# Performance work log

Hardware: AMD Instinct MI355X
Metric: run time of the kernel (lower is better)

## Reference

```python
import math
import jax
import jax.numpy as jnp
from jax import lax

D_MODEL = 1024
BATCH = 1
SEQ = 16384
DEPTH = 4

N_BRANCHES = 4
A_HEADS = 4
A_HEAD_DIM = 64
A_WIDTH = A_HEADS * A_HEAD_DIM
A_CHUNK = 64
B_PAIRS = ((128, 1), (512, 4), (2048, 16))
B_GROUPS = len(B_PAIRS)
B_HEADS = 4
B_HEAD_DIM = 64
B_WIDTH = B_HEADS * B_HEAD_DIM
B_QKV_WIDTH = B_GROUPS * B_WIDTH
C_HEADS = 4
C_HEAD_DIM = 64
C_WIDTH = C_HEADS * C_HEAD_DIM
C_CONV = 5
C_CHUNK = 64
D_Q_HEADS = 8
D_KV_HEADS = 2
D_HEAD_DIM = 64
D_Q_WIDTH = D_Q_HEADS * D_HEAD_DIM
D_KV_WIDTH = D_KV_HEADS * D_HEAD_DIM
D_WINDOW = 128
D_BLOCK = 128
ROPE_THETA = 10000.0
D_FF = 2816
N_EXPERTS = 8
TOP_K = 2
D_FF_EXPERT = 1408
MOE_BLOCK = 128
N_DENSE = (DEPTH + 1) // 2
N_MOE = DEPTH // 2
DEEPNORM_ALPHA = (2 * DEPTH) ** 0.25
DEEPNORM_BETA = (8 * DEPTH) ** -0.25
LN_EPS = 1e-5

IN_SEGMENTS = (
    ('gates', N_BRANCHES * D_MODEL),
    ('a_q', A_WIDTH), ('a_k', A_WIDTH), ('a_v', A_WIDTH), ('a_o', A_WIDTH),
    ('a_if', 2 * 2 * A_HEADS),
    ('b_q', B_QKV_WIDTH), ('b_k', B_QKV_WIDTH), ('b_v', B_QKV_WIDTH),
    ('c_qkv', 3 * C_WIDTH), ('c_gate', C_WIDTH), ('c_beta', 2 * C_HEADS), ('c_decay', 2 * C_HEADS),
    ('d_q', D_Q_WIDTH), ('d_k', D_KV_WIDTH), ('d_v', D_KV_WIDTH),
)
N_IN = sum(size for _, size in IN_SEGMENTS)


F32 = jnp.float32


def split_columns(proj):
    parts = {}
    off = 0
    for name, size in IN_SEGMENTS:
        parts[name] = proj[..., off:off + size]
        off += size
    return parts


def layer_norm(x, w, b):
    xf = x.astype(F32)
    mu = xf.mean(-1, keepdims=True)
    var = jnp.square(xf - mu).mean(-1, keepdims=True)
    return ((xf - mu) * lax.rsqrt(var + LN_EPS) * w.astype(F32) + b.astype(F32)).astype(x.dtype)


def rope_tables(seq_len, dim):
    inv_freq = ROPE_THETA ** (-jnp.arange(0, dim, 2, dtype=F32) / dim)
    ang = jnp.arange(seq_len, dtype=F32)[:, None] * inv_freq[None, :]
    return jnp.cos(ang), jnp.sin(ang)


def apply_rope(t, cos, sin):
    t = t.astype(F32)
    half = t.shape[-1] // 2
    t1, t2 = t[..., :half], t[..., half:]
    c = cos[None, :, None, :]
    s = sin[None, :, None, :]
    return jnp.concatenate([t1 * c - t2 * s, t2 * c + t1 * s], axis=-1)


def banded_attention(q, k, v, half_window, block, sink=None):
    Bn, T, Hq, Dh = q.shape
    Hkv = k.shape[2]
    G = Hq // Hkv
    nb = -(-T // block)
    Tp = nb * block
    pad = Tp - T
    qb = jnp.pad(q.astype(F32), ((0, 0), (0, pad), (0, 0), (0, 0))).reshape(Bn, nb, block, Hkv, G, Dh)
    kp = jnp.pad(k.astype(F32), ((0, 0), (block, pad + block), (0, 0), (0, 0))).reshape(Bn, nb + 2, block, Hkv, Dh)
    vp = jnp.pad(v.astype(F32), ((0, 0), (block, pad + block), (0, 0), (0, 0))).reshape(Bn, nb + 2, block, Hkv, Dh)
    kw = jnp.concatenate([kp[:, :-2], kp[:, 1:-1], kp[:, 2:]], axis=2)
    vw = jnp.concatenate([vp[:, :-2], vp[:, 1:-1], vp[:, 2:]], axis=2)
    qpos = jnp.arange(Tp).reshape(nb, block)
    kpos = (jnp.arange(nb)[:, None] - 1) * block + jnp.arange(3 * block)[None, :]
    valid = ((jnp.abs(qpos[:, :, None] - kpos[:, None, :]) <= half_window)
             & (kpos[:, None, :] >= 0) & (kpos[:, None, :] < T))
    s = jnp.einsum('bnqhgd,bnkhd->bnhgqk', qb, kw) * (Dh ** -0.5)
    s = jnp.where(valid[None, :, None, None], s, -jnp.inf)
    m = s.max(-1)
    if sink is not None:
        sink_b = sink.astype(F32).reshape(Hkv, G)[None, None, :, :, None]
        m = jnp.maximum(m, sink_b)
    p = jnp.exp(s - m[..., None])
    l = p.sum(-1)
    if sink is not None:
        l = l + jnp.exp(sink_b - m)
    acc = jnp.einsum('bnhgqk,bnkhd->bnqhgd', p, vw).reshape(Bn, Tp, Hq, Dh)[:, :T]
    m = m.transpose(0, 1, 4, 2, 3).reshape(Bn, Tp, Hq)[:, :T]
    l = l.transpose(0, 1, 4, 2, 3).reshape(Bn, Tp, Hq)[:, :T]
    return acc, m, l


def dilated_attention(q, k, v, window, dilation):
    Bn, S = q.shape[0], q.shape[1]
    half = window // (2 * dilation)
    sub = S // dilation

    def to_strided(t):
        rest = t.shape[2:]
        return t.reshape((Bn, sub, dilation) + rest).swapaxes(1, 2).reshape((Bn * dilation, sub) + rest)

    def from_strided(t):
        rest = t.shape[2:]
        return t.reshape((Bn, dilation, sub) + rest).swapaxes(1, 2).reshape((Bn, S) + rest)

    acc, m, l = banded_attention(to_strided(q), to_strided(k), to_strided(v), half, half)
    return from_strided(acc), from_strided(m), from_strided(l)


def mlstm_chunkwise(q, k, v, i_pre, log_f):
    Bn, H, S, Dh = q.shape
    L = A_CHUNK
    N = S // L
    q = q.reshape(Bn, H, N, L, Dh)
    k = k.reshape(Bn, H, N, L, Dh)
    v = v.reshape(Bn, H, N, L, Dh)
    ig = i_pre.reshape(Bn, H, N, L)
    b = jnp.cumsum(log_f.reshape(Bn, H, N, L), axis=-1)
    causal = jnp.tril(jnp.ones((L, L), bool))
    d_log = jnp.where(causal, b[..., :, None] - b[..., None, :] + ig[..., None, :], -jnp.inf)
    m_intra = d_log.max(-1)
    w_qk = jnp.exp(d_log - m_intra[..., None]) * jnp.einsum('bhntd,bhnsd->bhnts', q, k)
    intra_num = jnp.einsum('bhnts,bhnsd->bhntd', w_qk, v)
    intra_den = w_qk.sum(-1)
    b_last = b[..., -1]
    s_log = b_last[..., None] - b + ig
    m_chunk = s_log.max(-1)
    s_w = jnp.exp(s_log - m_chunk[..., None])
    c_chunk = jnp.einsum('bhnsd,bhnse->bhnde', k * s_w[..., None], v)
    n_chunk = jnp.einsum('bhns,bhnsd->bhnd', s_w, k)

    def step(carry, inp):
        c, n, m = carry
        bl, mc, cc, nc = inp
        m_new = jnp.maximum(bl + m, mc)
        dec = jnp.exp(bl + m - m_new)
        gain = jnp.exp(mc - m_new)
        c_new = dec[..., None, None] * c + gain[..., None, None] * cc
        n_new = dec[..., None] * n + gain[..., None] * nc
        return (c_new, n_new, m_new), (c, n, m)

    init = (jnp.zeros((Bn, H, Dh, Dh), F32), jnp.zeros((Bn, H, Dh), F32), jnp.zeros((Bn, H), F32))
    xs = (jnp.moveaxis(b_last, 2, 0), jnp.moveaxis(m_chunk, 2, 0),
          jnp.moveaxis(c_chunk, 2, 0), jnp.moveaxis(n_chunk, 2, 0))
    _, (c_prev, n_prev, m_prev) = lax.scan(step, init, xs)
    c_prev = jnp.moveaxis(c_prev, 0, 2)
    n_prev = jnp.moveaxis(n_prev, 0, 2)
    m_prev = jnp.moveaxis(m_prev, 0, 2)
    inter_log = b + m_prev[..., None]
    m_t = jnp.maximum(inter_log, m_intra)
    a_inter = jnp.exp(inter_log - m_t)
    a_intra = jnp.exp(m_intra - m_t)
    num = (a_inter[..., None] * jnp.einsum('bhntd,bhnde->bhnte', q, c_prev)
           + a_intra[..., None] * intra_num)
    den = a_inter * jnp.einsum('bhntd,bhnd->bhnt', q, n_prev) + a_intra * intra_den
    h = num / jnp.maximum(jnp.abs(den), jnp.exp(-m_t))[..., None]
    return h.reshape(Bn, H, S, Dh)


def gated_delta_chunkwise(q, k, v, beta, g):
    Bn, H, S, Dk = q.shape
    Dv = v.shape[-1]
    L = C_CHUNK
    N = S // L
    q = q.reshape(Bn, H, N, L, Dk)
    k = k.reshape(Bn, H, N, L, Dk)
    v = v.reshape(Bn, H, N, L, Dv)
    beta = beta.reshape(Bn, H, N, L)
    gc = jnp.cumsum(g.reshape(Bn, H, N, L), axis=-1)
    incl = jnp.tril(jnp.ones((L, L), bool))
    strict = jnp.tril(jnp.ones((L, L), bool), -1)
    decay = jnp.exp(jnp.where(incl, gc[..., :, None] - gc[..., None, :], -jnp.inf))
    k_beta = k * beta[..., None]
    a_strict = jnp.where(strict, jnp.einsum('bhnid,bhnjd->bhnij', k_beta, k) * decay, 0.0)
    rhs = jnp.concatenate([v * beta[..., None], k_beta * jnp.exp(gc)[..., None]], axis=-1)
    sol = lax.linalg.triangular_solve(a_strict, rhs, left_side=True, lower=True, unit_diagonal=True)
    u, w = sol[..., :Dv], sol[..., Dv:]
    attn = jnp.where(incl, jnp.einsum('bhnid,bhnjd->bhnij', q, k) * decay, 0.0)
    g_last = gc[..., -1]
    k_dec = k * jnp.exp(g_last[..., None] - gc)[..., None]

    def step(state, inp):
        u_n, w_n, kd_n, dl_n = inp
        v_new = u_n - jnp.einsum('bhld,bhde->bhle', w_n, state)
        new_state = dl_n[..., None, None] * state + jnp.einsum('bhld,bhle->bhde', kd_n, v_new)
        return new_state, (state, v_new)

    init = jnp.zeros((Bn, H, Dk, Dv), F32)
    xs = (jnp.moveaxis(u, 2, 0), jnp.moveaxis(w, 2, 0), jnp.moveaxis(k_dec, 2, 0),
          jnp.moveaxis(jnp.exp(g_last), 2, 0))
    _, (s_prev, v_new) = lax.scan(step, init, xs)
    s_prev = jnp.moveaxis(s_prev, 0, 2)
    v_new = jnp.moveaxis(v_new, 0, 2)
    o = (jnp.einsum('bhnld,bhnde->bhnle', q * jnp.exp(gc)[..., None], s_prev)
         + jnp.einsum('bhnij,bhnje->bhnie', attn, v_new))
    return o.reshape(Bn, H, S, Dv)


def flip_seq(t):
    return jnp.flip(t, axis=2)


def mlstm_branch(p, gate_bias, norm_w):
    Bn, S, _ = p['a_q'].shape
    to_heads = lambda t: t.astype(F32).reshape(Bn, S, A_HEADS, A_HEAD_DIM).transpose(0, 2, 1, 3)
    q = to_heads(p['a_q'])
    k = to_heads(p['a_k']) * (A_HEAD_DIM ** -0.5)
    v = to_heads(p['a_v'])
    gp = p['a_if'].astype(F32).reshape(Bn, S, 2, 2, A_HEADS) + gate_bias.astype(F32)
    gp = gp.transpose(2, 3, 0, 4, 1)
# ... rest of the reference not shown
```

## Files before the change

kernel.hip:

```cpp
#include <hip/hip_runtime.h>
#include <hip/hip_cooperative_groups.h>
#include <cstdio>
namespace cg = cooperative_groups;

typedef _Float16 h16;
typedef h16 h8v __attribute__((ext_vector_type(8)));
typedef h16 h4v __attribute__((ext_vector_type(4)));
typedef float f4v __attribute__((ext_vector_type(4)));
typedef float f16v __attribute__((ext_vector_type(16)));
typedef unsigned int u4v __attribute__((ext_vector_type(4)));
#define DI __device__ __forceinline__

constexpr int SEQ = 16384, DM = 1024, NIN = 9248, NSM = 5120;
constexpr int LDH = 72;
constexpr float ALPHA = 1.6817928305074290f;
constexpr int NSLOT = 33792;
constexpr int MLD = 68;

constexpr size_t OFF_X16 = 0;
constexpr size_t OFF_WSM = OFF_X16 + (size_t)SEQ * DM * 2;
constexpr size_t OFF_WG = OFF_WSM + (size_t)NSM * 1024 * 2;
constexpr size_t OFF_WBR = OFF_WG + (size_t)4096 * 1024 * 2;
constexpr size_t OFF_WOUT = OFF_WBR + (size_t)1280 * 1024 * 2;
constexpr size_t OFF_WFF = OFF_WOUT + (size_t)1024 * 1024 * 2;
constexpr size_t OFF_PS = OFF_WFF + (size_t)69206016;
constexpr size_t OFF_PSCAL = OFF_PS + (size_t)SEQ * NSM * 2;
constexpr size_t OFF_Y = OFF_PSCAL + (size_t)SEQ * 32 * 4;
constexpr size_t OFF_MERGED = OFF_Y + (size_t)SEQ * 1280 * 2;
constexpr size_t OFF_ROPE = OFF_MERGED + (size_t)SEQ * DM * 2;
constexpr size_t OFF_SCA = OFF_ROPE + (size_t)SEQ * 32 * 4 * 2;
constexpr size_t OFF_SCAS = OFF_SCA + (size_t)2048 * 4160 * 4;
// ... 6 lines not shown
constexpr size_t OFF_CVN = OFF_CS + (size_t)2048 * 4096 * 2;
constexpr size_t OFF_OB = OFF_CVN + (size_t)2048 * 4096 * 2;
constexpr size_t OFF_MLB = OFF_OB + (size_t)3 * SEQ * 256 * 2;
constexpr size_t OFF_MOE = OFF_MLB + (size_t)3 * SEQ * 4 * 2 * 4;
constexpr size_t MOE_CNT = OFF_MOE;
constexpr size_t MOE_TE = MOE_CNT + 256;
constexpr size_t MOE_TP = MOE_TE + 32768 * 4;
constexpr size_t MOE_TG = MOE_TP + 32768 * 4;
constexpr size_t MOE_TS = MOE_TG + 32768 * 4;
constexpr size_t MOE_ST = MOE_TS + 32768 * 4;
constexpr size_t MOE_SG = MOE_ST + (size_t)NSLOT * 4;
constexpr size_t OFF_BAR = (MOE_SG + (size_t)NSLOT * 4 + 255) & ~(size_t)255;
constexpr size_t WS_END = OFF_BAR + 16384;
constexpr size_t OFF_GATES = OFF_PS;
constexpr size_t OFF_H = OFF_PS;
constexpr size_t OFF_YB = OFF_PS + (size_t)NSLOT * 1408 * 2;

struct Params {
  const float* x; const float* w_in; const float* a_gate_bias; const float* a_norm_w; const float* c_conv_w;
  const float* c_a_log; const float* c_dt_bias; const float* c_norm_w; const float* d_sink;
  const float* w_br_a; const float* w_br_b; const float* w_br_c; const float* w_br_d; const float* w_out;
  const float* ln1_w; const float* ln1_b; const float* ln2_w; const float* ln2_b;
  const float* ffn_w1; const float* ffn_w3; const float* ffn_w2;
  const float* moe_router; const float* moe_w1; const float* moe_w3; const float* moe_w2;
  float* out; unsigned char* ws;
};

DI int otid() { int t = threadIdx.x; asm volatile("" : "+v"(t)); return t; }
DI float sigmoid_(float x) { return 1.f / (1.f + __expf(-x)); }
DI float silu_(float x) { return x / (1.f + __expf(-x)); }
DI float softplus_(float x) { return x > 20.f ? x : log1pf(__expf(x)); }
DI float logsigmoid_(float x) { return fminf(x, 0.f) - log1pf(__expf(-fabsf(x))); }
DI f4v mfma16(h8v a, h8v b, f4v c) { return __builtin_amdgcn_mfma_f32_16x16x32_f16(a, b, c, 0, 0, 0); }
DI f16v mfma32(h8v a, h8v b, f16v c) { return __builtin_amdgcn_mfma_f32_32x32x16_f16(a, b, c, 0, 0, 0); }
DI float wave_incl_sum(float v, int lane) {
#pragma unroll
  for (int o = 1; o < 64; o <<= 1) { float t = __shfl_up(v, o); if (lane >= o) v += t; }
  return v;
}
DI float wave_incl_max(float v, int lane) {
#pragma unroll
  for (int o = 1; o < 64; o <<= 1) { float t = __shfl_up(v, o); if (lane >= o) v = fmaxf(v, t); }
  return v;
// ... 129 lines not shown
  for (int i = gt; i < SEQ * DM / 4; i += gs) {
    float4 v = ((const float4*)p.x)[i];
    h4v o; o[0] = (h16)v.x; o[1] = (h16)v.y; o[2] = (h16)v.z; o[3] = (h16)v.w;
    *(h4v*)&x16[(size_t)i * 4] = o;
  }
}

template <bool GATHER>
DI void gemm_main(const h16* __restrict__ A, int lda, const int* __restrict__ idx, int m0,
                  const h16* __restrict__ B, int ldb, int n0, int K, h16* lds, f16v (&acc)[2][2]) {
  const int tid = otid(), lane = tid & 63, wv = tid >> 6, wm = wv >> 1, wn = wv & 1;
  h16* As = lds; h16* Bs = lds + 128 * LDH;
  const int lr = tid >> 1, lc = (tid & 1) * 32;
  const h16* ap = A + (size_t)(GATHER ? idx[m0 + lr] : (m0 + lr)) * lda + lc;
  const h16* bp = B + (size_t)(n0 + lr) * ldb + lc;
  u4v ra[2][4], rb[2][4];
  const int nk = K >> 6;
#pragma unroll
  for (int i = 0; i < 4; ++i) { ra[0][i] = *(const u4v*)(ap + 8 * i); rb[0][i] = *(const u4v*)(bp + 8 * i); }
#pragma unroll
  for (int i = 0; i < 4; ++i) { ra[1][i] = *(const u4v*)(ap + 64 + 8 * i); rb[1][i] = *(const u4v*)(bp + 64 + 8 * i); }
  ap += 128; bp += 128;
  for (int kt = 0; kt < nk; kt += 2) {
#pragma unroll
    for (int st = 0; st < 2; ++st) {
      __syncthreads();
#pragma unroll
      for (int i = 0; i < 4; ++i) { *(u4v*)&As[lr * LDH + lc + 8 * i] = ra[st][i]; *(u4v*)&Bs[lr * LDH + lc + 8 * i] = rb[st][i]; }
      __syncthreads();
      if (kt + st + 2 < nk) {
#pragma unroll
        for (int i = 0; i < 4; ++i) { ra[st][i] = *(const u4v*)(ap + 8 * i); rb[st][i] = *(const u4v*)(bp + 8 * i); }
        ap += 64; bp += 64;
      }
#pragma unroll
      for (int ks = 0; ks < 4; ++ks) {
        h8v af[2], bf[2];
#pragma unroll
        for (int i = 0; i < 2; ++i) af[i] = *(const h8v*)&As[(wm * 64 + i * 32 + (lane & 31)) * LDH + ks * 16 + 8 * (lane >> 5)];
#pragma unroll
        for (int j = 0; j < 2; ++j) bf[j] = *(const h8v*)&Bs[(wn * 64 + j * 32 + (lane & 31)) * LDH + ks * 16 + 8 * (lane >> 5)];
#pragma unroll
        for (int i = 0; i < 2; ++i)
#pragma unroll
          for (int j = 0; j < 2; ++j) acc[i][j] = mfma32(bf[j], af[i], acc[i][j]);
      }
    }
  }
}
template <bool GATHER>
DI void gemm_main1(const h16* __restrict__ A, int lda, const int* __restrict__ idx, int m0,
                  const h16* __restrict__ B, int ldb, int n0, int K, h16* lds, f16v (&acc)[2][2]) {
  const int tid = otid(), lane = tid & 63, wv = tid >> 6, wm = wv >> 1, wn = wv & 1;
  h16* As = lds; h16* Bs = lds + 128 * LDH;
  const int lr = tid >> 1, lc = (tid & 1) * 32;
  const h16* ap = A + (size_t)(GATHER ? idx[m0 + lr] : (m0 + lr)) * lda + lc;
  const h16* bp = B + (size_t)(n0 + lr) * ldb + lc;
  u4v ra[4], rb[4];
#pragma unroll
  for (int i = 0; i < 4; ++i) { ra[i] = *(const u4v*)(ap + 8 * i); rb[i] = *(const u4v*)(bp + 8 * i); }
  const int nk = K >> 6;
  for (int kt = 0; kt < nk; ++kt) {
    __syncthreads();
#pragma unroll
    for (int i = 0; i < 4; ++i) { *(u4v*)&As[lr * LDH + lc + 8 * i] = ra[i]; *(u4v*)&Bs[lr * LDH + lc + 8 * i] = rb[i]; }
    __syncthreads();
    if (kt + 1 < nk) {
      ap += 64; bp += 64;
#pragma unroll
      for (int i = 0; i < 4; ++i) { ra[i] = *(const u4v*)(ap + 8 * i); rb[i] = *(const u4v*)(bp + 8 * i); }
    }
#pragma unroll
// ... 12 lines not shown
}
DI void acc_zero(f16v (&acc)[2][2]) {
#pragma unroll
  for (int i = 0; i < 2; ++i)
#pragma unroll
    for (int j = 0; j < 2; ++j)
#pragma unroll
      for (int r = 0; r < 16; ++r) acc[i][j][r] = 0.f;
}
template <class Epi>
DI void gemm_epilogue(f16v (&acc)[2][2], int m0, int n0, Epi epi) {
  const int tid = otid(), lane = tid & 63, wv = tid >> 6, wm = wv >> 1, wn = wv & 1, h = lane >> 5;
#pragma unroll
  for (int i = 0; i < 2; ++i) {
    const int m = m0 + wm * 64 + i * 32 + (lane & 31);
#pragma unroll
    for (int g = 0; g < 4; ++g) {
      const int n = n0 + wn * 64 + 8 * g + 4 * h;
      f4v v0 = {acc[i][0][4 * g], acc[i][0][4 * g + 1], acc[i][0][4 * g + 2], acc[i][0][4 * g + 3]};
      f4v v1 = {acc[i][1][4 * g], acc[i][1][4 * g + 1], acc[i][1][4 * g + 2], acc[i][1][4 * g + 3]};
      epi(m, n, v0, v1);
    }
  }
}

DI void scal_unit(const Params& p, int l, int unit, float* lds) {
  const float* xs = (l == 0) ? p.x : p.out;
  const float* win = p.w_in + (size_t)l * 1024 * NIN;
  float* ps = (float*)(p.ws + OFF_PSCAL);
  float* xt = lds;
// ... 11 lines not shown
    __syncthreads();
#pragma unroll
    for (int ks = 0; ks < 16; ++ks) {
      const float a = xt[(16 * w + r) * 68 + ks * 4 + q];
      const float b0 = wt[(ks * 4 + q) * 32 + r], b1 = wt[(ks * 4 + q) * 32 + 16 + r];
      acc[0] = __builtin_amdgcn_mfma_f32_16x16x4f32(a, b0, acc[0], 0, 0, 0);
      acc[1] = __builtin_amdgcn_mfma_f32_16x16x4f32(a, b1, acc[1], 0, 0, 0);
    }
  }
#pragma unroll
  for (int nt = 0; nt < 2; ++nt)
#pragma unroll
    for (int rg = 0; rg < 4; ++rg) ps[(size_t)(t0 + 16 * w + 4 * q + rg) * 32 + 16 * nt + r] = acc[nt][rg];
}

DI void phase_p1(const Params& p, int l, int bid, int nb, unsigned char* smem) {
  unsigned char* ws = p.ws;
  const h16* x16 = (const h16*)(ws + OFF_X16);
  const h16* wsm = (const h16*)(ws + OFF_WSM);
  h16* ps = (h16*)(ws + OFF_PS);
  const float* rc = (const float*)(ws + OFF_ROPE);
  const float* rs = rc + (size_t)SEQ * 32;
  const int total = 256 + 128 * 40;
  for (int u = bid; u < total; u += nb) {
    if (u < 256) { scal_unit(p, l, u, (float*)smem); continue; }
    const int tl = u - 256, mt = tl / 40, nt = tl % 40, m0 = mt * 128, n0 = nt * 128;
    f16v acc[2][2]; acc_zero(acc);
    gemm_main<false>(x16, DM, nullptr, m0, wsm, 1024, n0, 1024, (h16*)smem, acc);
    gemm_epilogue(acc, m0, n0, [&](int m, int n, f4v v0, f4v v1) {
      const bool rope = (n >= 1024 && n < 2560) || (n >= 4352 && n < 4992);
      if (rope) {
        const int d = n & 31;
        f4v c = *(const f4v*)&rc[(size_t)m * 32 + d], s = *(const f4v*)&rs[(size_t)m * 32 + d];
        f4v o0 = v0 * c - v1 * s, o1 = v1 * c + v0 * s;
        v0 = o0; v1 = o1;
      }
      st_h4(&ps[(size_t)m * NSM + n], v0);
      st_h4(&ps[(size_t)m * NSM + n + 32], v1);
    });
  }
}

DI void img_store_nat(h16* img, int row, int seg, u4v a, u4v b) {
  *(u4v*)&img[row * LDH + 16 * seg] = a; *(u4v*)&img[row * LDH + 16 * seg + 8] = b;
// ... 16 lines not shown
  else { qcol = 4352 + head * 64; kcol = 4864 + (head >> 2) * 64; vcol = 4992 + (head >> 2) * 64; }
  __syncthreads();
  {
    const size_t pos = (size_t)r0 + (size_t)dil * (i0 + lrow);
    const h16* g = P + pos * NSM + qcol + 16 * seg;
    img_store_nat(Qi, lrow, seg, *(const u4v*)g, *(const u4v*)(g + 8));
  }
  float mrow[4], lsum[4];
  f4v O[4];
  float m_init = -1e30f, l_init = 0.f;
  if (mode == 1) { m_init = p.d_sink[l * 8 + head]; l_init = 1.f; }
#pragma unroll
  for (int i = 0; i < 4; ++i) { mrow[i] = m_init; lsum[i] = l_init; O[i] = (f4v){0.f, 0.f, 0.f, 0.f}; }
  for (int kb = 0; kb < NKB; ++kb) {
    const int j0 = i0 - W + 64 * kb;
    if (j0 < 0 || j0 >= sub_len) continue;
    __syncthreads();
    {
      const size_t pos = (size_t)r0 + (size_t)dil * (j0 + lrow);
      const h16* gk = P + pos * NSM + kcol + 16 * seg;
      const h16* gv = P + pos * NSM + vcol + 16 * seg;
      img_store_nat(Ki, lrow, seg, *(const u4v*)gk, *(const u4v*)(gk + 8));
      img_store_T(Vt, lrow, seg, *(const u4v*)gv, *(const u4v*)(gv + 8));
    }
    __syncthreads();
    f4v S[4];
#pragma unroll
    for (int i = 0; i < 4; ++i) S[i] = (f4v){0.f, 0.f, 0.f, 0.f};
    mm64(Qi, Ki, S, w, lane);
    float mx[4], al[4], rsum[4];
    bool vm[4][4];
#pragma unroll
    for (int rg = 0; rg < 4; ++rg) {
      const int row = 16 * w + 4 * q + rg;
      float m_ = -1e30f;
#pragma unroll
      for (int nt = 0; nt < 4; ++nt) {
        const int key = 16 * nt + r;
        const int delta = row - key + W - 64 * kb;
        const bool ok = (delta >= -W) && (delta <= W);
        vm[nt][rg] = ok;
        float s = S[nt][rg] * 0.125f;
        S[nt][rg] = s;
        if (ok) m_ = fmaxf(m_, s);
      }
      mx[rg] = grp16_max(m_);
    }
#pragma unroll
    for (int rg = 0; rg < 4; ++rg) {
      const float mn = fmaxf(mrow[rg], mx[rg]);
      al[rg] = __expf(mrow[rg] - mn);
      mrow[rg] = mn;
      float rs_ = 0.f;
#pragma unroll
      for (int nt = 0; nt < 4; ++nt) {
// ... 625 lines not shown
DI void phase_m3(const Params& p, int l, int bid, int nb, h16* lds) {
  const int total = 1024 + 1024 + 2048;
  for (int u = bid; u < total; u += nb) {
    int v = u;
    if (v < 1024) { mlstm_a3_unit(p, l, v & 3, v >> 2, lds); continue; }
    if ((v -= 1024) < 1024) { dn_c3_unit(p, l, v & 3, v >> 2, lds); continue; }
    bcombine_unit(p, v - 1024);
  }
}

DI void phase_gates(const Params& p, int bid, int nb, h16* lds) {
  unsigned char* ws = p.ws;
  const h16* x16 = (const h16*)(ws + OFF_X16);
  const h16* wg = (const h16*)(ws + OFF_WG);
  h16* G = (h16*)(ws + OFF_GATES);
  for (int u = bid; u < 128 * 32; u += nb) {
    const int m0 = (u >> 5) * 128, n0 = (u & 31) * 128;
    f16v acc[2][2]; acc_zero(acc);
    gemm_main<false>(x16, DM, nullptr, m0, wg, 1024, n0, 1024, lds, acc);
    gemm_epilogue(acc, m0, n0, [&](int m, int n, f4v v0, f4v v1) {
      f4v a, b;
#pragma unroll
      for (int i = 0; i < 4; ++i) { a[i] = sigmoid_(v0[i]); b[i] = sigmoid_(v1[i]); }
      st_h4(&G[(size_t)m * 4096 + n], a); st_h4(&G[(size_t)m * 4096 + n + 32], b);
    });
  }
}
DI void phase_merge(const Params& p, int bid, int nb, h16* lds) {
  unsigned char* ws = p.ws;
  const h16* Y = (const h16*)(ws + OFF_Y);
  const h16* wbr = (const h16*)(ws + OFF_WBR);
  const h16* G = (const h16*)(ws + OFF_GATES);
  h16* Mg = (h16*)(ws + OFF_MERGED);
  for (int u = bid; u < 128 * 8; u += nb) {
    const int m0 = (u >> 3) * 128, n0 = (u & 7) * 128;
    f16v macc[2][2]; acc_zero(macc);
#pragma unroll 1
    for (int b = 0; b < 4; ++b) {
      const int Kb = (b == 3) ? 512 : 256;
      f16v acc[2][2]; acc_zero(acc);
      gemm_main1<false>(Y + b * 256, 1280, nullptr, m0, wbr + (size_t)b * 262144, Kb, n0, Kb, lds, acc);
      const int tid = otid(), lane = tid & 63, wv = tid >> 6, wm = wv >> 1, wn = wv & 1, h = lane >> 5;
#pragma unroll
      for (int i = 0; i < 2; ++i) {
        const int m = m0 + wm * 64 + i * 32 + (lane & 31);
#pragma unroll
        for (int g = 0; g < 4; ++g) {
          const int n = n0 + wn * 64 + 8 * g + 4 * h;
          const h4v g0 = *(const h4v*)&G[(size_t)m * 4096 + b * 1024 + n];
          const h4v g1 = *(const h4v*)&G[(size_t)m * 4096 + b * 1024 + n + 32];
#pragma unroll
          for (int e = 0; e < 4; ++e) {
            macc[i][0][4 * g + e] += (float)g0[e] * acc[i][0][4 * g + e];
            macc[i][1][4 * g + e] += (float)g1[e] * acc[i][1][4 * g + e];
          }
        }
      }
    }
    gemm_epilogue(macc, m0, n0, [&](int m, int n, f4v v0, f4v v1) {
      st_h4(&Mg[(size_t)m * DM + n], v0); st_h4(&Mg[(size_t)m * DM + n + 32], v1);
    });
  }
}
DI void phase_resid_gemm(const Params& p, const h16* A, int lda, const h16* W, int K, const float* xres, int bid, int nb, h16* lds) {
  float* out = p.out;
  for (int u = bid; u < 128 * 8; u += nb) {
    const int m0 = (u >> 3) * 128, n0 = (u & 7) * 128;
    f16v acc[2][2]; acc_zero(acc);
    gemm_main<false>(A, lda, nullptr, m0, W, K, n0, K, lds, acc);
    gemm_epilogue(acc, m0, n0, [&](int m, int n, f4v v0, f4v v1) {
      const f4v x0 = *(const f4v*)&xres[(size_t)m * DM + n], x1 = *(const f4v*)&xres[(size_t)m * DM + n + 32];
      *(f4v*)&out[(size_t)m * DM + n] = ALPHA * x0 + v0;
      *(f4v*)&out[(size_t)m * DM + n + 32] = ALPHA * x1 + v1;
    });
  }
}
DI void phase_ffn1_dense(const Params& p, int bid, int nb, h16* lds) {
  unsigned char* ws = p.ws;
  const h16* x16 = (const h16*)(ws + OFF_X16);
  const h16* w13 = (const h16*)(ws + OFF_WFF);
  h16* H = (h16*)(ws + OFF_H);
  for (int u = bid; u < 128 * 44; u += nb) {
    const int m0 = (u / 44) * 128, n0 = (u % 44) * 128;
    f16v acc[2][2]; acc_zero(acc);
    gemm_main<false>(x16, DM, nullptr, m0, w13, 1024, n0, 1024, lds, acc);
    gemm_epilogue(acc, m0, n0, [&](int m, int n, f4v v0, f4v v1) {
      f4v hq;
#pragma unroll
      for (int i = 0; i < 4; ++i) hq[i] = silu_(v0[i]) * v1[i];
      st_h4(&H[(size_t)m * 2816 + (n >> 6) * 32 + (n & 31)], hq);
    });
  }
}
DI void moe_prefix(const int* cnt, int (&pstart)[9]) {
  int s = 0;
#pragma unroll
  for (int e = 0; e < 8; ++e) { pstart[e] = s; s += (cnt[e] + 127) & ~127; }
  pstart[8] = s;
}
DI void phase_ffn1_moe(const Params& p, int bid, int nb, h16* lds) {
  unsigned char* ws = p.ws;
  const h16* x16 = (const h16*)(ws + OFF_X16);
  const h16* w13 = (const h16*)(ws + OFF_WFF);
  h16* H = (h16*)(ws + OFF_H);
  const int* st = (const int*)(ws + MOE_ST);
  int ps[9]; moe_prefix((const int*)(ws + MOE_CNT), ps);
  const int ntl = (ps[8] >> 7) * 22;
  for (int u = bid; u < ntl; u += nb) {
    const int mt = u / 22, m0 = mt * 128, n0 = (u % 22) * 128;
    int e = 0;
#pragma unroll
    for (int i = 1; i < 8; ++i) if (m0 >= ps[i]) e = i;
    f16v acc[2][2]; acc_zero(acc);
    gemm_main<true>(x16, DM, st, m0, w13 + (size_t)e * 2816 * 1024, 1024, n0, 1024, lds, acc);
    gemm_epilogue(acc, m0, n0, [&](int m, int n, f4v v0, f4v v1) {
      f4v hq;
#pragma unroll
      for (int i = 0; i < 4; ++i) hq[i] = silu_(v0[i]) * v1[i];
      st_h4(&H[(size_t)m * 1408 + (n >> 6) * 32 + (n & 31)], hq);
    });
  }
}
DI void phase_ffn2_moe(const Params& p, int bid, int nb, h16* lds) {
  unsigned char* ws = p.ws;
  const h16* H = (const h16*)(ws + OFF_H);
  const h16* w2 = (const h16*)(ws + OFF_WFF) + (size_t)8 * 2816 * 1024;
  h16* YB = (h16*)(ws + OFF_YB);
  const float* sg = (const float*)(ws + MOE_SG);
  int ps[9]; moe_prefix((const int*)(ws + MOE_CNT), ps);
  const int ntl = (ps[8] >> 7) * 8;
  for (int u = bid; u < ntl; u += nb) {
    const int mt = u >> 3, m0 = mt * 128, n0 = (u & 7) * 128;
    int e = 0;
#pragma unroll
    for (int i = 1; i < 8; ++i) if (m0 >= ps[i]) e = i;
    f16v acc[2][2]; acc_zero(acc);
    gemm_main<false>(H, 1408, nullptr, m0, w2 + (size_t)e * 1024 * 1408, 1408, n0, 1408, lds, acc);
    gemm_epilogue(acc, m0, n0, [&](int m, int n, f4v v0, f4v v1) {
      const float g = sg[m];
      st_h4(&YB[(size_t)m * DM + n], g * v0); st_h4(&YB[(size_t)m * DM + n + 32], g * v1);
    });
  }
}

DI void phase_ln(const Params& p, int l, int which, int bid, int nb) {
  unsigned char* ws = p.ws;
  const bool moe = (l & 1);
  const bool moe_in = moe && which == 2;
  const bool router = moe && which == 1;
  const float* lw = (which == 1 ? p.ln1_w : p.ln2_w) + l * DM;
  const float* lb = (which == 1 ? p.ln1_b : p.ln2_b) + l * DM;
  float* out = p.out;
  h16* x16 = (h16*)(ws + OFF_X16);
// ... 135 lines not shown
      const unsigned tg = og / nx;
      if (og + 1u == (tg + 1u) * nx) xb_add(&bar[XB_TOPGEN], 1u);
      else XB_SPIN(xb_ld(&bar[XB_TOPGEN]) == tg, bar);
      __builtin_amdgcn_fence(__ATOMIC_ACQUIRE, "agent");
      xb_add(&bar[XB_XGEN(b.x)], 1u);
      asm volatile("s_waitcnt vmcnt(0)" ::: "memory");
    } else {
      XB_SPIN(xb_ld(&bar[XB_XGEN(b.x)]) == gen, bar);
      __builtin_amdgcn_fence(__ATOMIC_ACQUIRE, "agent");
      asm volatile("s_waitcnt vmcnt(0)" ::: "memory");
    }
  }
  __syncthreads();
}

__global__ void __launch_bounds__(256, 2) fwd_megakernel(Params p) {
  cg::grid_group grid = cg::this_grid();
  __shared__ __attribute__((aligned(16))) unsigned char smem[58368];
  h16* lds = (h16*)smem;
  const int bid = blockIdx.x, nb = gridDim.x;
  unsigned char* ws = p.ws;
  __shared__ u4v xb_words;
  if (threadIdx.x == 0) xb_words = (u4v){0u, 0u, 0u, 0u};
  __syncthreads();
  XcdBarrier xb = xcd_barrier_post((unsigned*)(ws + OFF_BAR), (volatile LAS unsigned*)&xb_words);

  phase_init(p, bid, nb);
  phase_convert(p, 0, bid, nb, lds);
  grid.sync();
  for (int l = 0; l < 4; ++l) {
    phase_p1(p, l, bid, nb, smem);
    xcd_barrier(xb);
    phase_m1(p, l, bid, nb, lds);
    xcd_barrier(xb);
    phase_m2(p, l, bid, nb, lds);
    xcd_barrier(xb);
    phase_m3(p, l, bid, nb, lds);
    xcd_barrier(xb);
    phase_gates(p, bid, nb, lds);
    xcd_barrier(xb);
    phase_merge(p, bid, nb, lds);
    xcd_barrier(xb);
    phase_resid_gemm(p, (const h16*)(ws + OFF_MERGED), DM, (const h16*)(ws + OFF_WOUT), 1024, (l == 0) ? p.x : p.out, bid, nb, lds);
    xcd_barrier(xb);
    phase_ln(p, l, 1, bid, nb);
    xcd_barrier(xb);
    if (l & 1) {
      phase_assign(p, bid, nb);
      xcd_barrier(xb);
      phase_ffn1_moe(p, bid, nb, lds);
      xcd_barrier(xb);
      phase_ffn2_moe(p, bid, nb, lds);
      xcd_barrier(xb);
    } else {
      phase_ffn1_dense(p, bid, nb, lds);
      xcd_barrier(xb);
      phase_resid_gemm(p, (const h16*)(ws + OFF_H), 2816, (const h16*)(ws + OFF_WFF) + (size_t)5632 * 1024, 2816, p.out, bid, nb, lds);
      xcd_barrier(xb);
    }
    phase_ln(p, l, 2, bid, nb);
    if (l + 1 < 4) { phase_convert(p, l + 1, bid, nb, lds); xcd_barrier(xb); }
  }
}

extern "C" void kernel_launch(void* const* d_in, const int* in_sizes, int n_in, void* d_out, int out_size, void* d_ws, size_t ws_size, hipStream_t stream) {
  static int grid_blocks = 0;
  if (!grid_blocks) {
    int dev = 0, cus = 0, per_cu = 0;
    hipGetDevice(&dev);
    hipDeviceGetAttribute(&cus, hipDeviceAttributeMultiprocessorCount, dev);
    hipOccupancyMaxActiveBlocksPerMultiprocessor(&per_cu, fwd_megakernel, 256, 0);
    if (per_cu > 2) per_cu = 2;
    if (per_cu < 1) per_cu = 1;
    grid_blocks = cus * per_cu;
    if (ws_size < WS_END) fprintf(stderr, "workspace too small: %zu < %zu\n", ws_size, (size_t)WS_END);
  }
  Params p{};
  const float* const* in = (const float* const*)d_in;
  p.x = in[0]; p.w_in = in[1]; p.a_gate_bias = in[2]; p.a_norm_w = in[3]; p.c_conv_w = in[4]; p.c_a_log = in[5]; p.c_dt_bias = in[6];
  p.c_norm_w = in[7]; p.d_sink = in[8]; p.w_br_a = in[9]; p.w_br_b = in[10]; p.w_br_c = in[11]; p.w_br_d = in[12]; p.w_out = in[13];
  p.ln1_w = in[14]; p.ln1_b = in[15]; p.ln2_w = in[16]; p.ln2_b = in[17]; p.ffn_w1 = in[18]; p.ffn_w3 = in[19]; p.ffn_w2 = in[20];
  p.moe_router = in[21]; p.moe_w1 = in[22]; p.moe_w3 = in[23]; p.moe_w2 = in[24];
  p.out = (float*)d_out; p.ws = (unsigned char*)d_ws;
  void* args[] = {&p};
  hipMemsetAsync((unsigned char*)d_ws + OFF_BAR, 0, XCD_BAR_WORDS * 4, stream);
  hipError_t e = hipLaunchCooperativeKernel((void*)fwd_megakernel, dim3(grid_blocks), dim3(256), args, 0, stream);
  if (e != hipSuccess) fprintf(stderr, "cooperative launch failed: %s (grid %d)\n", hipGetErrorString(e), grid_blocks);
}
```

Measured before the change: 8.819 ms.

## Switch megakernel to 512-thread blocks with 256x256 double-buffered GEMM tiles

Relaunches the megakernel as one 512-thread block per CU with 144KB of dynamic LDS in place of two 256-thread blocks per CU. The large GEMMs (input projection, gates, residual, dense and MoE FFN) now use 256x256 tiles with double-buffered LDS and a single sync per k-step, which raises data reuse per loaded tile. Non-GEMM phases treat each half-block as a virtual block with its own LDS half. MoE slots are padded to 256 rows and YB is aliased onto the Y buffer. The dilated attention loop no longer skips out-of-range key blocks and masks them instead, so all threads reach the barriers. Risks: larger tiles mean fewer work units and worse tail balance, higher register pressure, and the buffer aliasing must not overlap live data.

```diff
diff --git a/kernel.hip b/kernel.hip
--- a/kernel.hip
+++ b/kernel.hip
@@ -14,7 +14,9 @@
 constexpr int SEQ = 16384, DM = 1024, NIN = 9248, NSM = 5120;
 constexpr int LDH = 72;
 constexpr float ALPHA = 1.6817928305074290f;
-constexpr int NSLOT = 33792;
+constexpr int NSLOT = 34816;
+constexpr int HALF_LDS = 58368;
+constexpr int LDS_BYTES = 147456;
 constexpr int MLD = 68;
 
 constexpr size_t OFF_X16 = 0;
@@ -51,7 +53,7 @@
 constexpr size_t WS_END = OFF_BAR + 16384;
 constexpr size_t OFF_GATES = OFF_PS;
 constexpr size_t OFF_H = OFF_PS;
-constexpr size_t OFF_YB = OFF_PS + (size_t)NSLOT * 1408 * 2;
+constexpr size_t OFF_YB = OFF_Y;
 
 struct Params {
   const float* x; const float* w_in; const float* a_gate_bias; const float* a_norm_w; const float* c_conv_w;
@@ -63,7 +65,8 @@
   float* out; unsigned char* ws;
 };
 
-DI int otid() { int t = threadIdx.x; asm volatile("" : "+v"(t)); return t; }
+DI int otid() { int t = threadIdx.x & 255; asm volatile("" : "+v"(t)); return t; }
+DI int otid512() { int t = threadIdx.x; asm volatile("" : "+v"(t)); return t; }
 DI float sigmoid_(float x) { return 1.f / (1.f + __expf(-x)); }
 DI float silu_(float x) { return x / (1.f + __expf(-x)); }
 DI float softplus_(float x) { return x > 20.f ? x : log1pf(__expf(x)); }
@@ -223,48 +226,6 @@
   const int lr = tid >> 1, lc = (tid & 1) * 32;
   const h16* ap = A + (size_t)(GATHER ? idx[m0 + lr] : (m0 + lr)) * lda + lc;
   const h16* bp = B + (size_t)(n0 + lr) * ldb + lc;
-  u4v ra[2][4], rb[2][4];
-  const int nk = K >> 6;
-#pragma unroll
-  for (int i = 0; i < 4; ++i) { ra[0][i] = *(const u4v*)(ap + 8 * i); rb[0][i] = *(const u4v*)(bp + 8 * i); }
-#pragma unroll
-  for (int i = 0; i < 4; ++i) { ra[1][i] = *(const u4v*)(ap + 64 + 8 * i); rb[1][i] = *(const u4v*)(bp + 64 + 8 * i); }
-  ap += 128; bp += 128;
-  for (int kt = 0; kt < nk; kt += 2) {
-#pragma unroll
-    for (int st = 0; st < 2; ++st) {
-      __syncthreads();
-#pragma unroll
-      for (int i = 0; i < 4; ++i) { *(u4v*)&As[lr * LDH + lc + 8 * i] = ra[st][i]; *(u4v*)&Bs[lr * LDH + lc + 8 * i] = rb[st][i]; }
-      __syncthreads();
-      if (kt + st + 2 < nk) {
-#pragma unroll
-        for (int i = 0; i < 4; ++i) { ra[st][i] = *(const u4v*)(ap + 8 * i); rb[st][i] = *(const u4v*)(bp + 8 * i); }
-        ap += 64; bp += 64;
-      }
-#pragma unroll
-      for (int ks = 0; ks < 4; ++ks) {
-        h8v af[2], bf[2];
-#pragma unroll
-        for (int i = 0; i < 2; ++i) af[i] = *(const h8v*)&As[(wm * 64 + i * 32 + (lane & 31)) * LDH + ks * 16 + 8 * (lane >> 5)];
-#pragma unroll
-        for (int j = 0; j < 2; ++j) bf[j] = *(const h8v*)&Bs[(wn * 64 + j * 32 + (lane & 31)) * LDH + ks * 16 + 8 * (lane >> 5)];
-#pragma unroll
-        for (int i = 0; i < 2; ++i)
-#pragma unroll
-          for (int j = 0; j < 2; ++j) acc[i][j] = mfma32(bf[j], af[i], acc[i][j]);
-      }
-    }
-  }
-}
-template <bool GATHER>
-DI void gemm_main1(const h16* __restrict__ A, int lda, const int* __restrict__ idx, int m0,
-                  const h16* __restrict__ B, int ldb, int n0, int K, h16* lds, f16v (&acc)[2][2]) {
-  const int tid = otid(), lane = tid & 63, wv = tid >> 6, wm = wv >> 1, wn = wv & 1;
-  h16* As = lds; h16* Bs = lds + 128 * LDH;
-  const int lr = tid >> 1, lc = (tid & 1) * 32;
-  const h16* ap = A + (size_t)(GATHER ? idx[m0 + lr] : (m0 + lr)) * lda + lc;
-  const h16* bp = B + (size_t)(n0 + lr) * ldb + lc;
   u4v ra[4], rb[4];
 #pragma unroll
   for (int i = 0; i < 4; ++i) { ra[i] = *(const u4v*)(ap + 8 * i); rb[i] = *(const u4v*)(bp + 8 * i); }
@@ -307,6 +268,81 @@
 #pragma unroll
   for (int i = 0; i < 2; ++i) {
     const int m = m0 + wm * 64 + i * 32 + (lane & 31);
+#pragma unroll
+    for (int g = 0; g < 4; ++g) {
+      const int n = n0 + wn * 64 + 8 * g + 4 * h;
+      f4v v0 = {acc[i][0][4 * g], acc[i][0][4 * g + 1], acc[i][0][4 * g + 2], acc[i][0][4 * g + 3]};
+      f4v v1 = {acc[i][1][4 * g], acc[i][1][4 * g + 1], acc[i][1][4 * g + 2], acc[i][1][4 * g + 3]};
+      epi(m, n, v0, v1);
+    }
+  }
+}
+
+
+template <bool GATHER>
+DI void gemm256_main(const h16* __restrict__ A, int lda, const int* __restrict__ idx, int m0,
+                     const h16* __restrict__ B, int ldb, int n0, int K, h16* lds, f16v (&acc)[4][2]) {
+  const int tid = otid512(), lane = tid & 63, wv = tid >> 6, wm = wv >> 2, wn = wv & 3;
+  const int lr = tid >> 1, lc = (tid & 1) * 32;
+  unsigned ao = (unsigned)(GATHER ? idx[m0 + lr] : (m0 + lr)) * (unsigned)lda + lc;
+  unsigned bo = (unsigned)(n0 + lr) * (unsigned)ldb + lc;
+  const h16* ap = A; const h16* bp = B;
+#define AP_ (ap + ao)
+#define BP_ (bp + bo)
+  u4v ra[4], rb[4];
+  const int nk = K >> 6;
+  __syncthreads();
+#pragma unroll
+  for (int i = 0; i < 4; ++i) { ra[i] = *(const u4v*)(AP_ + 8 * i); rb[i] = *(const u4v*)(BP_ + 8 * i); }
+  ao += 64; bo += 64;
+#pragma unroll
+  for (int i = 0; i < 4; ++i) { *(u4v*)&lds[lr * LDH + lc + 8 * i] = ra[i]; *(u4v*)&lds[(256 + lr) * LDH + lc + 8 * i] = rb[i]; }
+#pragma unroll
+  for (int i = 0; i < 4; ++i) { ra[i] = *(const u4v*)(AP_ + 8 * i); rb[i] = *(const u4v*)(BP_ + 8 * i); }
+  ao += 64; bo += 64;
+  __syncthreads();
+  for (int kt = 0; kt < nk; ++kt) {
+    const h16* As = lds + (kt & 1) * (512 * LDH);
+    const h16* Bs = As + 256 * LDH;
+    h16* Wn = lds + ((kt & 1) ^ 1) * (512 * LDH);
+    if (kt + 1 < nk) {
+#pragma unroll
+      for (int i = 0; i < 4; ++i) { *(u4v*)&Wn[lr * LDH + lc + 8 * i] = ra[i]; *(u4v*)&Wn[(256 + lr) * LDH + lc + 8 * i] = rb[i]; }
+    }
+    if (kt + 2 < nk) {
+#pragma unroll
+      for (int i = 0; i < 4; ++i) { ra[i] = *(const u4v*)(AP_ + 8 * i); rb[i] = *(const u4v*)(BP_ + 8 * i); }
+      ao += 64; bo += 64;
+    }
+#pragma unroll 2
+    for (int ks = 0; ks < 4; ++ks) {
+      h8v af[4], bf[2];
+#pragma unroll
+      for (int i = 0; i < 4; ++i) af[i] = *(const h8v*)&As[(wm * 128 + i * 32 + (lane & 31)) * LDH + ks * 16 + 8 * (lane >> 5)];
+#pragma unroll
+      for (int j = 0; j < 2; ++j) bf[j] = *(const h8v*)&Bs[(wn * 64 + j * 32 + (lane & 31)) * LDH + ks * 16 + 8 * (lane >> 5)];
+#pragma unroll
+      for (int i = 0; i < 4; ++i)
+#pragma unroll
+        for (int j = 0; j < 2; ++j) acc[i][j] = mfma32(bf[j], af[i], acc[i][j]);
+    }
+    __syncthreads();
+  }
+}
+DI void acc256_zero(f16v (&acc)[4][2]) {
+#pragma unroll
+  for (int i = 0; i < 4; ++i)
+#pragma unroll
+    for (int j = 0; j < 2; ++j)
+#pragma unroll
+      for (int r = 0; r < 16; ++r) acc[i][j][r] = 0.f;
+}
+template <class Epi>
+DI void gemm256_epilogue(f16v (&acc)[4][2], int m0, int n0, Epi epi) {
+  const int tid = otid512(), lane = tid & 63, wv = tid >> 6, wm = wv >> 2, wn = wv & 3, h = lane >> 5;
+#pragma unroll
+  for (int i = 0; i < 4; ++i) {
+    const int m = m0 + wm * 128 + i * 32 + (lane & 31);
 #pragma unroll
     for (int g = 0; g < 4; ++g) {
       const int n = n0 + wn * 64 + 8 * g + 4 * h;
@@ -348,20 +384,19 @@
     for (int rg = 0; rg < 4; ++rg) ps[(size_t)(t0 + 16 * w + 4 * q + rg) * 32 + 16 * nt + r] = acc[nt][rg];
 }
 
-DI void phase_p1(const Params& p, int l, int bid, int nb, unsigned char* smem) {
+DI void phase_p1(const Params& p, int l, int bid, int nb, int vb, int vnb, unsigned char* smem, unsigned char* smem_half) {
   unsigned char* ws = p.ws;
   const h16* x16 = (const h16*)(ws + OFF_X16);
   const h16* wsm = (const h16*)(ws + OFF_WSM);
   h16* ps = (h16*)(ws + OFF_PS);
   const float* rc = (const float*)(ws + OFF_ROPE);
   const float* rs = rc + (size_t)SEQ * 32;
-  const int total = 256 + 128 * 40;
-  for (int u = bid; u < total; u += nb) {
-    if (u < 256) { scal_unit(p, l, u, (float*)smem); continue; }
-    const int tl = u - 256, mt = tl / 40, nt = tl % 40, m0 = mt * 128, n0 = nt * 128;
-    f16v acc[2][2]; acc_zero(acc);
-    gemm_main<false>(x16, DM, nullptr, m0, wsm, 1024, n0, 1024, (h16*)smem, acc);
-    gemm_epilogue(acc, m0, n0, [&](int m, int n, f4v v0, f4v v1) {
+  for (int u = vb; u < 256; u += vnb) scal_unit(p, l, u, (float*)smem_half);
+  for (int u = bid; u < 64 * 20; u += nb) {
+    const int m0 = (u / 20) * 256, n0 = (u % 20) * 256;
+    f16v acc[4][2]; acc256_zero(acc);
+    gemm256_main<false>(x16, DM, nullptr, m0, wsm, 1024, n0, 1024, (h16*)smem, acc);
+    gemm256_epilogue(acc, m0, n0, [&](int m, int n, f4v v0, f4v v1) {
       const bool rope = (n >= 1024 && n < 2560) || (n >= 4352 && n < 4992);
       if (rope) {
         const int d = n & 31;
@@ -408,10 +443,11 @@
   for (int i = 0; i < 4; ++i) { mrow[i] = m_init; lsum[i] = l_init; O[i] = (f4v){0.f, 0.f, 0.f, 0.f}; }
   for (int kb = 0; kb < NKB; ++kb) {
     const int j0 = i0 - W + 64 * kb;
-    if (j0 < 0 || j0 >= sub_len) continue;
+    const bool inr = (j0 >= 0) && (j0 < sub_len);
+    const int j0c = inr ? j0 : i0;
     __syncthreads();
     {
-      const size_t pos = (size_t)r0 + (size_t)dil * (j0 + lrow);
+      const size_t pos = (size_t)r0 + (size_t)dil * (j0c + lrow);
       const h16* gk = P + pos * NSM + kcol + 16 * seg;
       const h16* gv = P + pos * NSM + vcol + 16 * seg;
       img_store_nat(Ki, lrow, seg, *(const u4v*)gk, *(const u4v*)(gk + 8));
@@ -432,7 +468,7 @@
       for (int nt = 0; nt < 4; ++nt) {
         const int key = 16 * nt + r;
         const int delta = row - key + W - 64 * kb;
-        const bool ok = (delta >= -W) && (delta <= W);
+        const bool ok = inr && (delta >= -W) && (delta <= W);
         vm[nt][rg] = ok;
         float s = S[nt][rg] * 0.125f;
         S[nt][rg] = s;
@@ -1088,11 +1124,11 @@
   const h16* x16 = (const h16*)(ws + OFF_X16);
   const h16* wg = (const h16*)(ws + OFF_WG);
   h16* G = (h16*)(ws + OFF_GATES);
-  for (int u = bid; u < 128 * 32; u += nb) {
-    const int m0 = (u >> 5) * 128, n0 = (u & 31) * 128;
-    f16v acc[2][2]; acc_zero(acc);
-    gemm_main<false>(x16, DM, nullptr, m0, wg, 1024, n0, 1024, lds, acc);
-    gemm_epilogue(acc, m0, n0, [&](int m, int n, f4v v0, f4v v1) {
+  for (int u = bid; u < 64 * 16; u += nb) {
+    const int m0 = (u >> 4) * 256, n0 = (u & 15) * 256;
+    f16v acc[4][2]; acc256_zero(acc);
+    gemm256_main<false>(x16, DM, nullptr, m0, wg, 1024, n0, 1024, lds, acc);
+    gemm256_epilogue(acc, m0, n0, [&](int m, int n, f4v v0, f4v v1) {
       f4v a, b;
 #pragma unroll
       for (int i = 0; i < 4; ++i) { a[i] = sigmoid_(v0[i]); b[i] = sigmoid_(v1[i]); }
@@ -1113,7 +1149,7 @@
     for (int b = 0; b < 4; ++b) {
       const int Kb = (b == 3) ? 512 : 256;
       f16v acc[2][2]; acc_zero(acc);
-      gemm_main1<false>(Y + b * 256, 1280, nullptr, m0, wbr + (size_t)b * 262144, Kb, n0, Kb, lds, acc);
+      gemm_main<false>(Y + b * 256, 1280, nullptr, m0, wbr + (size_t)b * 262144, Kb, n0, Kb, lds, acc);
       const int tid = otid(), lane = tid & 63, wv = tid >> 6, wm = wv >> 1, wn = wv & 1, h = lane >> 5;
 #pragma unroll
       for (int i = 0; i < 2; ++i) {
@@ -1138,11 +1174,11 @@
 }
 DI void phase_resid_gemm(const Params& p, const h16* A, int lda, const h16* W, int K, const float* xres, int bid, int nb, h16* lds) {
   float* out = p.out;
-  for (int u = bid; u < 128 * 8; u += nb) {
-    const int m0 = (u >> 3) * 128, n0 = (u & 7) * 128;
-    f16v acc[2][2]; acc_zero(acc);
-    gemm_main<false>(A, lda, nullptr, m0, W, K, n0, K, lds, acc);
-    gemm_epilogue(acc, m0, n0, [&](int m, int n, f4v v0, f4v v1) {
+  for (int u = bid; u < 64 * 4; u += nb) {
+    const int m0 = (u >> 2) * 256, n0 = (u & 3) * 256;
+    f16v acc[4][2]; acc256_zero(acc);
+    gemm256_main<false>(A, lda, nullptr, m0, W, K, n0, K, lds, acc);
+    gemm256_epilogue(acc, m0, n0, [&](int m, int n, f4v v0, f4v v1) {
       const f4v x0 = *(const f4v*)&xres[(size_t)m * DM + n], x1 = *(const f4v*)&xres[(size_t)m * DM + n + 32];
       *(f4v*)&out[(size_t)m * DM + n] = ALPHA * x0 + v0;
       *(f4v*)&out[(size_t)m * DM + n + 32] = ALPHA * x1 + v1;
@@ -1154,11 +1190,11 @@
   const h16* x16 = (const h16*)(ws + OFF_X16);
   const h16* w13 = (const h16*)(ws + OFF_WFF);
   h16* H = (h16*)(ws + OFF_H);
-  for (int u = bid; u < 128 * 44; u += nb) {
-    const int m0 = (u / 44) * 128, n0 = (u % 44) * 128;
-    f16v acc[2][2]; acc_zero(acc);
-    gemm_main<false>(x16, DM, nullptr, m0, w13, 1024, n0, 1024, lds, acc);
-    gemm_epilogue(acc, m0, n0, [&](int m, int n, f4v v0, f4v v1) {
+  for (int u = bid; u < 64 * 22; u += nb) {
+    const int m0 = (u / 22) * 256, n0 = (u % 22) * 256;
+    f16v acc[4][2]; acc256_zero(acc);
+    gemm256_main<false>(x16, DM, nullptr, m0, w13, 1024, n0, 1024, lds, acc);
+    gemm256_epilogue(acc, m0, n0, [&](int m, int n, f4v v0, f4v v1) {
       f4v hq;
 #pragma unroll
       for (int i = 0; i < 4; ++i) hq[i] = silu_(v0[i]) * v1[i];
@@ -1169,7 +1205,7 @@
 DI void moe_prefix(const int* cnt, int (&pstart)[9]) {
   int s = 0;
 #pragma unroll
-  for (int e = 0; e < 8; ++e) { pstart[e] = s; s += (cnt[e] + 127) & ~127; }
+  for (int e = 0; e < 8; ++e) { pstart[e] = s; s += (cnt[e] + 255) & ~255; }
   pstart[8] = s;
 }
 DI void phase_ffn1_moe(const Params& p, int bid, int nb, h16* lds) {
@@ -1179,15 +1215,15 @@
   h16* H = (h16*)(ws + OFF_H);
   const int* st = (const int*)(ws + MOE_ST);
   int ps[9]; moe_prefix((const int*)(ws + MOE_CNT), ps);
-  const int ntl = (ps[8] >> 7) * 22;
+  const int ntl = (ps[8] >> 8) * 11;
   for (int u = bid; u < ntl; u += nb) {
-    const int mt = u / 22, m0 = mt * 128, n0 = (u % 22) * 128;
+    const int mt = u / 11, m0 = mt * 256, n0 = (u % 11) * 256;
     int e = 0;
 #pragma unroll
     for (int i = 1; i < 8; ++i) if (m0 >= ps[i]) e = i;
-    f16v acc[2][2]; acc_zero(acc);
-    gemm_main<true>(x16, DM, st, m0, w13 + (size_t)e * 2816 * 1024, 1024, n0, 1024, lds, acc);
-    gemm_epilogue(acc, m0, n0, [&](int m, int n, f4v v0, f4v v1) {
+    f16v acc[4][2]; acc256_zero(acc);
+    gemm256_main<true>(x16, DM, st, m0, w13 + (size_t)e * 2816 * 1024, 1024, n0, 1024, lds, acc);
+    gemm256_epilogue(acc, m0, n0, [&](int m, int n, f4v v0, f4v v1) {
       f4v hq;
 #pragma unroll
       for (int i = 0; i < 4; ++i) hq[i] = silu_(v0[i]) * v1[i];
@@ -1202,15 +1238,15 @@
   h16* YB = (h16*)(ws + OFF_YB);
   const float* sg = (const float*)(ws + MOE_SG);
   int ps[9]; moe_prefix((const int*)(ws + MOE_CNT), ps);
-  const int ntl = (ps[8] >> 7) * 8;
+  const int ntl = (ps[8] >> 8) * 4;
   for (int u = bid; u < ntl; u += nb) {
-    const int mt = u >> 3, m0 = mt * 128, n0 = (u & 7) * 128;
+    const int mt = u >> 2, m0 = mt * 256, n0 = (u & 3) * 256;
     int e = 0;
 #pragma unroll
     for (int i = 1; i < 8; ++i) if (m0 >= ps[i]) e = i;
-    f16v acc[2][2]; acc_zero(acc);
-    gemm_main<false>(H, 1408, nullptr, m0, w2 + (size_t)e * 1024 * 1408, 1408, n0, 1408, lds, acc);
-    gemm_epilogue(acc, m0, n0, [&](int m, int n, f4v v0, f4v v1) {
+    f16v acc[4][2]; acc256_zero(acc);
+    gemm256_main<false>(H, 1408, nullptr, m0, w2 + (size_t)e * 1024 * 1408, 1408, n0, 1408, lds, acc);
+    gemm256_epilogue(acc, m0, n0, [&](int m, int n, f4v v0, f4v v1) {
       const float g = sg[m];
       st_h4(&YB[(size_t)m * DM + n], g * v0); st_h4(&YB[(size_t)m * DM + n + 32], g * v1);
     });
@@ -1376,39 +1412,44 @@
   __syncthreads();
 }
 
-__global__ void __launch_bounds__(256, 2) fwd_megakernel(Params p) {
+extern __shared__ __attribute__((aligned(16))) unsigned char smem_dyn[];
+__global__ void __launch_bounds__(512) fwd_megakernel(Params p) {
   cg::grid_group grid = cg::this_grid();
-  __shared__ __attribute__((aligned(16))) unsigned char smem[58368];
+  unsigned char* smem = smem_dyn;
+  const int half = threadIdx.x >> 8;
+  unsigned char* smem_half = smem_dyn + half * HALF_LDS;
   h16* lds = (h16*)smem;
+  h16* ldh = (h16*)smem_half;
   const int bid = blockIdx.x, nb = gridDim.x;
+  const int vb = bid * 2 + half, vnb = nb * 2;
   unsigned char* ws = p.ws;
   __shared__ u4v xb_words;
   if (threadIdx.x == 0) xb_words = (u4v){0u, 0u, 0u, 0u};
   __syncthreads();
   XcdBarrier xb = xcd_barrier_post((unsigned*)(ws + OFF_BAR), (volatile LAS unsigned*)&xb_words);
 
-  phase_init(p, bid, nb);
-  phase_convert(p, 0, bid, nb, lds);
+  phase_init(p, vb, vnb);
+  phase_convert(p, 0, vb, vnb, ldh);
   grid.sync();
   for (int l = 0; l < 4; ++l) {
-    phase_p1(p, l, bid, nb, smem);
+    phase_p1(p, l, bid, nb, vb, vnb, smem, smem_half);
     xcd_barrier(xb);
-    phase_m1(p, l, bid, nb, lds);
+    phase_m1(p, l, vb, vnb, ldh);
     xcd_barrier(xb);
-    phase_m2(p, l, bid, nb, lds);
+    phase_m2(p, l, vb, vnb, ldh);
     xcd_barrier(xb);
-    phase_m3(p, l, bid, nb, lds);
+    phase_m3(p, l, vb, vnb, ldh);
     xcd_barrier(xb);
     phase_gates(p, bid, nb, lds);
     xcd_barrier(xb);
-    phase_merge(p, bid, nb, lds);
+    phase_merge(p, vb, vnb, ldh);
     xcd_barrier(xb);
     phase_resid_gemm(p, (const h16*)(ws + OFF_MERGED), DM, (const h16*)(ws + OFF_WOUT), 1024, (l == 0) ? p.x : p.out, bid, nb, lds);
     xcd_barrier(xb);
-    phase_ln(p, l, 1, bid, nb);
+    phase_ln(p, l, 1, vb, vnb);
     xcd_barrier(xb);
     if (l & 1) {
-      phase_assign(p, bid, nb);
+      phase_assign(p, vb, vnb);
       xcd_barrier(xb);
       phase_ffn1_moe(p, bid, nb, lds);
       xcd_barrier(xb);
@@ -1420,8 +1461,8 @@
       phase_resid_gemm(p, (const h16*)(ws + OFF_H), 2816, (const h16*)(ws + OFF_WFF) + (size_t)5632 * 1024, 2816, p.out, bid, nb, lds);
       xcd_barrier(xb);
     }
-    phase_ln(p, l, 2, bid, nb);
-    if (l + 1 < 4) { phase_convert(p, l + 1, bid, nb, lds); xcd_barrier(xb); }
+    phase_ln(p, l, 2, vb, vnb);
+    if (l + 1 < 4) { phase_convert(p, l + 1, vb, vnb, ldh); xcd_barrier(xb); }
   }
 }
 
@@ -1431,8 +1472,9 @@
     int dev = 0, cus = 0, per_cu = 0;
     hipGetDevice(&dev);
     hipDeviceGetAttribute(&cus, hipDeviceAttributeMultiprocessorCount, dev);
-    hipOccupancyMaxActiveBlocksPerMultiprocessor(&per_cu, fwd_megakernel, 256, 0);
-    if (per_cu > 2) per_cu = 2;
+    hipFuncSetAttribute((const void*)fwd_megakernel, hipFuncAttributeMaxDynamicSharedMemorySize, LDS_BYTES);
+    hipOccupancyMaxActiveBlocksPerMultiprocessor(&per_cu, fwd_megakernel, 512, LDS_BYTES);
+    if (per_cu > 1) per_cu = 1;
     if (per_cu < 1) per_cu = 1;
     grid_blocks = cus * per_cu;
     if (ws_size < WS_END) fprintf(stderr, "workspace too small: %zu < %zu\n", ws_size, (size_t)WS_END);
@@ -1446,6 +1488,6 @@
   p.out = (float*)d_out; p.ws = (unsigned char*)d_ws;
   void* args[] = {&p};
   hipMemsetAsync((unsigned char*)d_ws + OFF_BAR, 0, XCD_BAR_WORDS * 4, stream);
-  hipError_t e = hipLaunchCooperativeKernel((void*)fwd_megakernel, dim3(grid_blocks), dim3(256), args, 0, stream);
+  hipError_t e = hipLaunchCooperativeKernel((void*)fwd_megakernel, dim3(grid_blocks), dim3(512), args, LDS_BYTES, stream);
   if (e != hipSuccess) fprintf(stderr, "cooperative launch failed: %s (grid %d)\n", hipGetErrorString(e), grid_blocks);
 }
```

New measurement: 8.432 ms. 1.05x faster.
